# Optimization experiments

Measured on AMD Instinct MI355X. Metric: run time of the kernel, lower is better.

## Reference

```python
import math
import jax, jax.numpy as jnp
from jax import lax

D_MODEL = 1024
BATCH = 32
SEQ = 256
DEPTH = 2
DEC_BATCH = 2
DEC_SEQ = 4096
PAST_LEN = 256

GRID_W = 64
N_GROUPS = 4
GROUP_W = D_MODEL // N_GROUPS
D_MIX = N_GROUPS * GROUP_W
HEAD_DIM = 64
N_HEADS_GROUP = GROUP_W // HEAD_DIM
N_SEGMENTS = 10
W_IN_COLS = N_SEGMENTS * GROUP_W
CONV_K = 31
NA_WIN_R = 8
NA_WIN_C = 16
DIFF_SUB = HEAD_DIM // 2
ROPE_BASE = 10000.0
CHUNK = 128
Q_BLOCK = 128
PEER_HEADS = 8
PEER_NKEYS = 128
PEER_EXPERTS = PEER_NKEYS * PEER_NKEYS
PEER_DKEY = 256
PEER_TOPK = 16
TOKEN_BLOCK = 128
EPS = 1e-6
NEG = -1e30


def rms_norm(x, g):
    xf = x.astype(jnp.float32)
    y = xf * lax.rsqrt(jnp.mean(xf * xf, axis=-1, keepdims=True) + EPS)
    return (y * g.astype(jnp.float32)).astype(x.dtype)


def layer_norm(x, g, b):
    xf = x.astype(jnp.float32)
    mu = jnp.mean(xf, axis=-1, keepdims=True)
    xc = xf - mu
    y = xc * lax.rsqrt(jnp.mean(xc * xc, axis=-1, keepdims=True) + EPS)
    return (y * g.astype(jnp.float32) + b.astype(jnp.float32)).astype(x.dtype)


def adaln(cond, w_mod, b_mod):
    m = jax.nn.silu(cond) @ w_mod + b_mod
    return tuple(jnp.split(m[:, None, :], 6, axis=-1))


def split_heads(x):
    B, L, _ = x.shape
    return x.reshape(B, L, N_HEADS_GROUP, HEAD_DIM).transpose(0, 2, 1, 3)


def merge_heads(x):
    B, H, L, d = x.shape
    return x.transpose(0, 2, 1, 3).reshape(B, L, H * d)


def rope_1d(x, pos):
    half = x.shape[-1] // 2
    inv = ROPE_BASE ** (-jnp.arange(half, dtype=jnp.float32) / half)
    ang = pos[:, None] * inv[None, :]
    cos = jnp.cos(ang).astype(x.dtype)
    sin = jnp.sin(ang).astype(x.dtype)
    x1, x2 = x[..., :half], x[..., half:]
    return jnp.concatenate([x1 * cos - x2 * sin, x1 * sin + x2 * cos], axis=-1)


def axial_rope(x):
    t = jnp.arange(x.shape[-2])
    rows = (t // GRID_W).astype(jnp.float32)
    cols = (t % GRID_W).astype(jnp.float32)
    h = x.shape[-1] // 2
    return jnp.concatenate([rope_1d(x[..., :h], rows), rope_1d(x[..., h:], cols)], axis=-1)


def sweep_queries(fn, *qs):
    B, H, L, _ = qs[0].shape
    nb = L // Q_BLOCK
    blocks = tuple(q.reshape(B, H, nb, Q_BLOCK, q.shape[-1]).transpose(2, 0, 1, 3, 4) for q in qs)
    out = lax.map(lambda qb: fn(*qb), blocks)
    return out.transpose(1, 2, 0, 3, 4).reshape(B, H, L, out.shape[-1])


def softmax_attend(q, k, v):
    scale = q.shape[-1] ** -0.5
    def blk(qb):
        s = jnp.einsum('bhqd,bhkd->bhqk', qb, k).astype(jnp.float32) * scale
        p = jax.nn.softmax(s, axis=-1)
        return jnp.einsum('bhqk,bhkd->bhqd', p.astype(v.dtype), v)
    return sweep_queries(blk, q)


def diff_attend(q1, q2, k1, k2, v, lam):
    scale = DIFF_SUB ** -0.5
    def blk(q1b, q2b):
        s1 = jnp.einsum('bhqd,bhkd->bhqk', q1b, k1).astype(jnp.float32) * scale
        s2 = jnp.einsum('bhqd,bhkd->bhqk', q2b, k2).astype(jnp.float32) * scale
        a = jax.nn.softmax(s1, axis=-1) - lam * jax.nn.softmax(s2, axis=-1)
        return jnp.einsum('bhqk,bhkd->bhqd', a.astype(v.dtype), v)
    return sweep_queries(blk, q1, q2)


def neighbourhood_attend(q, k, v, ck, cv, rel_bias):
    B, H, S, d = q.shape
    rows = S // GRID_W
    wr = min(NA_WIN_R, rows)
    r = jnp.arange(rows)
    r0 = jnp.clip(r - wr // 2, 0, rows - wr)
    row_idx = r0[:, None] + jnp.arange(wr)[None, :]
    dr = row_idx - r[:, None]
    c = jnp.arange(GRID_W)
    c0 = jnp.clip(c - NA_WIN_C // 2, 0, GRID_W - NA_WIN_C)
    in_win = (c[None, :] >= c0[:, None]) & (c[None, :] < c0[:, None] + NA_WIN_C)
    dc_idx = jnp.clip(c[None, :] - c[:, None] + NA_WIN_C - 1, 0, 2 * NA_WIN_C - 2)
    rb = rel_bias[:, dr + NA_WIN_R - 1]
    bias = jnp.take(rb, dc_idx, axis=-1).transpose(0, 1, 3, 2, 4)
    qg = q.reshape(B, H, rows, GRID_W, d)
    kg = k.reshape(B, H, rows, GRID_W, d)[:, :, row_idx]
    vg = v.reshape(B, H, rows, GRID_W, d)[:, :, row_idx]
    scale = d ** -0.5
    s_loc = jnp.einsum('bhrqd,bhrwkd->bhrqwk', qg, kg).astype(jnp.float32) * scale + bias[None].astype(jnp.float32)
    s_loc = jnp.where(in_win[:, None, :], s_loc, NEG)
    s_ctx = jnp.einsum('bhrqd,bhmd->bhrqm', qg, ck).astype(jnp.float32) * scale
    n_loc = wr * GRID_W
    s = jnp.concatenate([s_loc.reshape(B, H, rows, GRID_W, n_loc), s_ctx], axis=-1)
    p = jax.nn.softmax(s, axis=-1).astype(v.dtype)
    p_loc = p[..., :n_loc].reshape(B, H, rows, GRID_W, wr, GRID_W)
    o = (jnp.einsum('bhrqwk,bhrwkd->bhrqd', p_loc, vg)
         + jnp.einsum('bhrqm,bhmd->bhrqd', p[..., n_loc:], cv))
    return o.reshape(B, H, S, d)


def conv_module(a, gate, w, b, ln_g, ln_b):
    y = a * jax.nn.sigmoid(gate)
    y = lax.conv_general_dilated(y, w[:, None, :], window_strides=(1,), padding='SAME',
                                 dimension_numbers=('NWC', 'WIO', 'NWC'),
                                 feature_group_count=GROUP_W) + b
    return jax.nn.silu(layer_norm(y, ln_g, ln_b))


def chunk_gmlp(u, v, ln_g, ln_b, ws, bs):
    u = jax.nn.gelu(u)
    v = layer_norm(jax.nn.gelu(v), ln_g, ln_b)
    B, L, _ = v.shape
    vg = v.reshape(B, L // CHUNK, CHUNK, N_HEADS_GROUP, GROUP_W // N_HEADS_GROUP)
    s = jnp.einsum('gij,bnjgc->bnigc', ws, vg) + bs.T[None, None, :, :, None]
    return u * s.reshape(B, L, GROUP_W)


def peer_ffn(h, wq, sub_keys, pu, pv):
    B, L, D = h.shape
    hb = h.reshape((B * L) // TOKEN_BLOCK, TOKEN_BLOCK, D)
    def blk(xb):
        q = (xb @ wq).reshape(TOKEN_BLOCK, PEER_HEADS, 2, PEER_DKEY // 2)
        s = jnp.einsum('thpk,pnk->thpn', q, sub_keys).astype(jnp.float32)
        sv, si = lax.top_k(s, PEER_TOPK)
        cand_s = (sv[:, :, 0, :, None] + sv[:, :, 1, None, :]).reshape(TOKEN_BLOCK, PEER_HEADS, PEER_TOPK * PEER_TOPK)
        cand_i = (si[:, :, 0, :, None] * PEER_NKEYS + si[:, :, 1, None, :]).reshape(TOKEN_BLOCK, PEER_HEADS, PEER_TOPK * PEER_TOPK)
        top_s, pos = lax.top_k(cand_s, PEER_TOPK)
        eidx = jnp.take_along_axis(cand_i, pos, axis=-1)
        g = jax.nn.softmax(top_s, axis=-1)
        a = jnp.einsum('thkd,td->thk', pu[eidx], xb)
        w = (jax.nn.gelu(a.astype(jnp.float32)) * g).astype(xb.dtype)
        return jnp.einsum('thk,thkd->td', w, pv[eidx])
    return lax.map(blk, hb).reshape(B, L, D)


def trunk_layer(x, mod, p, lam_init, ctx_kv=None):
    latent = ctx_kv is not None
    B, L, _ = x.shape
    sh1, sc1, g1, sh2, sc2, g2 = mod
    h = rms_norm(x, p['norm1']) * (1 + sc1) + sh1
    parts = jnp.split(h @ p['w_in'], N_SEGMENTS, axis=-1)
    conv_o = conv_module(parts[0], parts[1], p['conv_w'], p['conv_b'], p['conv_ln_g'], p['conv_ln_b'])
    nq = rms_norm(split_heads(parts[2]), p['na_qn'])
    nk = rms_norm(split_heads(parts[3]), p['na_kn'])
    nv = split_heads(parts[4])
    if latent:
        na_o = neighbourhood_attend(nq, nk, nv, ctx_kv[0], ctx_kv[1], p['na_bias'])
    else:
        na_o = softmax_attend(nq, nk, nv)
    sub = (B, N_HEADS_GROUP, L, 2, DIFF_SUB)
    dq = rms_norm(split_heads(parts[5]).reshape(sub), p['diff_qn'])
    dk = rms_norm(split_heads(parts[6]).reshape(sub), p['diff_kn'])
    dv = split_heads(parts[7])
    dq1, dq2, dk1, dk2 = dq[..., 0, :], dq[..., 1, :], dk[..., 0, :], dk[..., 1, :]
    if latent:
        ck, cv = ctx_kv[2], ctx_kv[3]
        dq1, dq2 = axial_rope(dq1), axial_rope(dq2)
        dk1 = jnp.concatenate([axial_rope(dk1), ck[..., :DIFF_SUB]], axis=2)
        dk2 = jnp.concatenate([axial_rope(dk2), ck[..., DIFF_SUB:]], axis=2)
        dvals = jnp.concatenate([dv, cv], axis=2)
    else:
        dvals = dv
    dl = p['diff_lambda'].astype(jnp.float32)
    lam = jnp.exp(jnp.sum(dl[0] * dl[1])) - jnp.exp(jnp.sum(dl[2] * dl[3])) + lam_init
    diff_o = diff_attend(dq1, dq2, dk1, dk2, dvals, lam)
    diff_o = rms_norm(diff_o, p['diff_subln']) * (1.0 - lam_init)
    gm_o = chunk_gmlp(parts[8], parts[9], p['gmlp_ln_g'], p['gmlp_ln_b'], p['gmlp_ws'], p['gmlp_bs'])
    mixed = jnp.concatenate([conv_o, merge_heads(na_o), merge_heads(diff_o), gm_o], axis=-1) @ p['w_out']
    x = x + g1 * mixed
    h2 = rms_norm(x, p['norm2']) * (1 + sc2) + sh2
    x = x + g2 * peer_ffn(h2, p['peer_wq'], p['peer_sub_keys'], p['peer_u'], p['peer_v'])
    if latent:
        return x, None
    dk_flat = dk.reshape(B, N_HEADS_GROUP, L, HEAD_DIM)
    return x, (jnp.stack([nk, nv], axis=1), jnp.stack([dk_flat, dv], axis=1))


def setup_inputs(seed: int = 0) -> dict:
    key = jax.random.key(seed)
    ks = iter(jax.random.split(key, 40))
    def nrm(shape, s):
        return jax.random.normal(next(ks), shape, jnp.float32) * s
    cache_shape = (DEC_BATCH, DEPTH, 2, N_HEADS_GROUP, PAST_LEN, HEAD_DIM)
    return {
        'x_prompt': nrm((BATCH, SEQ, D_MODEL), 1.0),
        'x_sample': nrm((DEC_BATCH, DEC_SEQ, D_MODEL), 1.0),
        'cache_na_kv': nrm(cache_shape, 1.0),
        'cache_diff_kv': nrm(cache_shape, 1.0),
        'c': nrm((DEC_BATCH, D_MODEL), 1.0),
        'c_ctx': nrm((D_MODEL,), 1.0),
        'w_mod': nrm((DEPTH, D_MODEL, 6 * D_MODEL), 0.5 * D_MODEL ** -0.5),
        'b_mod': nrm((DEPTH, 6 * D_MODEL), 0.02),
        'norm1_g': 1.0 + nrm((DEPTH, D_MODEL), 0.1),
        'norm2_g': 1.0 + nrm((DEPTH, D_MODEL), 0.1),
        'w_in': nrm((DEPTH, D_MODEL, W_IN_COLS), D_MODEL ** -0.5),
        'conv_w': nrm((DEPTH, CONV_K, GROUP_W), CONV_K ** -0.5),
        'conv_b': nrm((DEPTH, GROUP_W), 0.02),
        'conv_ln_g': 1.0 + nrm((DEPTH, GROUP_W), 0.1),
        'conv_ln_b': nrm((DEPTH, GROUP_W), 0.02),
        'na_qn_g': 1.0 + nrm((DEPTH, HEAD_DIM), 0.1),
        'na_kn_g': 1.0 + nrm((DEPTH, HEAD_DIM), 0.1),
        'na_rel_bias': nrm((DEPTH, N_HEADS_GROUP, 2 * NA_WIN_R - 1, 2 * NA_WIN_C - 1), 0.1),
        'diff_qn_g': 1.0 + nrm((DEPTH, DIFF_SUB), 0.1),
        'diff_kn_g': 1.0 + nrm((DEPTH, DIFF_SUB), 0.1),
        'diff_lambda': nrm((DEPTH, 4, DIFF_SUB), 0.1),
# ... rest of the reference not shown
```

## Files before the change

### kernel.hip

```cpp
#include <hip/hip_runtime.h>
#include <hip/hip_cooperative_groups.h>
#include <cstdio>
namespace cg = cooperative_groups;

#define DI __device__ __forceinline__
typedef unsigned short u16;
typedef unsigned int u32;
using bf16x8 = __attribute__((ext_vector_type(8))) short;
using f32x16 = __attribute__((ext_vector_type(16))) float;
using u32x4 = __attribute__((ext_vector_type(4))) unsigned;
using u32x2 = __attribute__((ext_vector_type(2))) unsigned;
#define MFMA32(a, b, c) __builtin_amdgcn_mfma_f32_32x32x16_bf16((a), (b), (c), 0, 0, 0)

#ifndef PROBE_EPI4
#define PROBE_EPI4 1
#endif
#ifndef PROBE_EPI2
#define PROBE_EPI2 1
#endif
#ifndef EXTRA_SYNCS
#define EXTRA_SYNCS 0
#endif
#ifndef DUP_PHASE
#define DUP_PHASE -1
// ... 238 lines not shown
      wsp<u16>(p, OFF_CKD)[i] = (u16)f2bf(p.in[3][sk]);
      wsp<u16>(p, OFF_CVD)[dv] = (u16)f2bf(p.in[3][sv]);
    }
  }
  if (bid == (nb > 1 ? 1 : 0)) {
    for (int i = tid; i < 512; i += 256) {
      int pos = i >> 3, k = i & 7;
      const float invs[8] = {1.0f, 0.31622776601683794f, 0.1f, 0.031622776601683794f, 0.01f, 0.0031622776601683794f, 0.001f, 0.00031622776601683794f};
      float inv = invs[0];
#pragma unroll
      for (int q = 1; q < 8; ++q) inv = (k == q) ? invs[q] : inv;
      float ang = (float)pos * inv;
      float rev = ang * 0.15915494309189535f;
      rev = rev - floorf(rev);
      wsp<float>(p, OFF_ROPE)[i * 2 + 0] = __builtin_amdgcn_cosf(rev);
      wsp<float>(p, OFF_ROPE)[i * 2 + 1] = __builtin_amdgcn_sinf(rev);
    }
  }
}

DI void phase_norm(const Params& p, int l, int which) {
  const int tid = tid_opaque(), lane = tid & 63;
  const int gw = blockIdx.x * 4 + (tid >> 6), nw = gridDim.x * 4;
  const float* gam = p.in[which == 0 ? 8 : 9] + l * 1024;
  u16* H = wsp<u16>(p, OFF_H);
  for (int tb = gw; tb < T; tb += nw * 4) {
    float4 v[4][4];
    float ss[4];
#pragma unroll
    for (int u = 0; u < 4; ++u) {
      const int t = tb + u * nw;
      if (t < T) {
        const float* xr = (which == 0) ? xin_row(p, l, t) : wsp<float>(p, OFF_XMID) + (size_t)t * 1024;
#pragma unroll
        for (int i = 0; i < 4; ++i) v[u][i] = *(const float4*)(xr + i * 256 + lane * 4);
      } else {
#pragma unroll
        for (int i = 0; i < 4; ++i) v[u][i] = make_float4(0.f, 0.f, 0.f, 0.f);
      }
    }
#pragma unroll
    for (int u = 0; u < 4; ++u) {
      float s = 0.f;
#pragma unroll
      for (int i = 0; i < 4; ++i) s += v[u][i].x * v[u][i].x + v[u][i].y * v[u][i].y + v[u][i].z * v[u][i].z + v[u][i].w * v[u][i].w;
      ss[u] = wave_sum(s);
    }
#pragma unroll
    for (int u = 0; u < 4; ++u) {
      const int t = tb + u * nw;
      if (t < T) {
        const float* md = wsp<float>(p, OFF_MOD) + (size_t)(l * 3 + mod_row(t)) * 6144 + (which == 0 ? 0 : 3072);
        const float rs = rsqrtf(ss[u] * (1.f / 1024.f) + EPS);
#pragma unroll
        for (int i = 0; i < 4; ++i) {
          int n = i * 256 + lane * 4;
          float4 g = *(const float4*)(gam + n), sh = *(const float4*)(md + n), sc = *(const float4*)(md + 1024 + n);
          float o0 = v[u][i].x * rs * g.x * (1.f + sc.x) + sh.x;
          float o1 = v[u][i].y * rs * g.y * (1.f + sc.y) + sh.y;
          float o2 = v[u][i].z * rs * g.z * (1.f + sc.z) + sh.z;
          float o3 = v[u][i].w * rs * g.w * (1.f + sc.w) + sh.w;
          u32x2 o; o[0] = pack2(o0, o1); o[1] = pack2(o2, o3);
          *(u32x2*)(H + (size_t)t * 1024 + n) = o;
        }
      }
    }
  }
}

struct GemmPre { u32x4 ra[4], rb[4]; };
DI void gemm_prefetch(const int tid, const u16* A, const u16* Bt, int K, int m0, int n0, GemmPre& pre) {
  const int lrow = tid >> 3, lkc = (tid & 7) * 8;
  const u16* ag = A + (size_t)(m0 + lrow) * K + lkc;
  const u16* bg = Bt + (size_t)(n0 + lrow) * K + lkc;
#pragma unroll
  for (int i = 0; i < 4; ++i) { pre.ra[i] = *(const u32x4*)(ag + (size_t)i * 32 * K); pre.rb[i] = *(const u32x4*)(bg + (size_t)i * 32 * K); }
}
template <bool PRE = false>
DI void gemm_main(const int tid, const u16* A, const u16* Bt, int K, int m0, int n0, u16* sm, f32x16 (&acc)[2][2], int lda = 0, int ldb = 0, const GemmPre* pre = nullptr) {
  if (lda == 0) lda = K;
  if (ldb == 0) ldb = K;
  const int lane = tid & 63, w = tid >> 6, r = lane & 31, h = lane >> 5;
  const int wm = w >> 1, wn = w & 1;
  const int lrow = tid >> 3, lkc = (tid & 7) * 8;
  const u16* ag = A + (size_t)(m0 + lrow) * lda + lkc;
  const u16* bg = Bt + (size_t)(n0 + lrow) * ldb + lkc;
  u32x4 ra[4], rb[4];
#pragma unroll
  for (int a = 0; a < 2; ++a)
#pragma unroll
    for (int b = 0; b < 2; ++b)
#pragma unroll
      for (int i = 0; i < 16; ++i) acc[a][b][i] = 0.f;
  __syncthreads();
  if (PRE) {
#pragma unroll
    for (int i = 0; i < 4; ++i) { ra[i] = pre->ra[i]; rb[i] = pre->rb[i]; }
  } else {
#pragma unroll
    for (int i = 0; i < 4; ++i) { ra[i] = *(const u32x4*)(ag + (size_t)i * 32 * lda); rb[i] = *(const u32x4*)(bg + (size_t)i * 32 * ldb); }
  }
#pragma unroll
  for (int i = 0; i < 4; ++i) {
    *(u32x4*)(sm + (lrow + 32 * i) * 72 + lkc) = ra[i];
    *(u32x4*)(sm + 9216 + (lrow + 32 * i) * 72 + lkc) = rb[i];
  }
  __syncthreads();
  const int nk = K >> 6;
#pragma nounroll
  for (int kt = 0; kt < nk; ++kt) {
    const bool more = (kt + 1 < nk);
    if (more) {
#pragma unroll
      for (int i = 0; i < 4; ++i) {
        ra[i] = *(const u32x4*)(ag + (size_t)i * 32 * lda + (kt + 1) * 64);
        rb[i] = *(const u32x4*)(bg + (size_t)i * 32 * ldb + (kt + 1) * 64);
      }
    }
    const u16* sa = sm + (kt & 1) * 18432;
    const u16* sb = sa + 9216;
    {
      bf16x8 af[4][2], bfr[4][2];
#pragma unroll
      for (int ks = 0; ks < 4; ++ks) {
#pragma unroll
        for (int mt = 0; mt < 2; ++mt) af[ks][mt] = *(const bf16x8*)(sa + (wm * 64 + mt * 32 + r) * 72 + ks * 16 + 8 * h);
#pragma unroll
        for (int nt = 0; nt < 2; ++nt) bfr[ks][nt] = *(const bf16x8*)(sb + (wn * 64 + nt * 32 + r) * 72 + ks * 16 + 8 * h);
      }
      __builtin_amdgcn_sched_barrier(0);
#pragma unroll
      for (int ks = 0; ks < 4; ++ks)
#pragma unroll
        for (int mt = 0; mt < 2; ++mt)
#pragma unroll
          for (int nt = 0; nt < 2; ++nt) acc[mt][nt] = MFMA32(af[ks][mt], bfr[ks][nt], acc[mt][nt]);
      __builtin_amdgcn_sched_barrier(0);
    }
    if (more) {
      u16* da = sm + ((kt + 1) & 1) * 18432;
#pragma unroll
      for (int i = 0; i < 4; ++i) {
        *(u32x4*)(da + (lrow + 32 * i) * 72 + lkc) = ra[i];
        *(u32x4*)(da + 9216 + (lrow + 32 * i) * 72 + lkc) = rb[i];
      }
    }
    __syncthreads();
  }
}

template <int STRIDE = 129>
DI void acc_to_lds(const int tid, const f32x16 (&acc)[2][2], float* Ct) {
  const int lane = tid & 63, w = tid >> 6, r = lane & 31, h = lane >> 5;
  const int wm = w >> 1, wn = w & 1;
#pragma unroll
  for (int mt = 0; mt < 2; ++mt)
#pragma unroll
    for (int nt = 0; nt < 2; ++nt)
#pragma unroll
      for (int i = 0; i < 16; ++i) Ct[(wm * 64 + mt * 32 + crow(i, h)) * STRIDE + wn * 64 + nt * 32 + r] = acc[mt][nt][i];
}

DI void fusedwq_item(const Params& p, int item, unsigned char* smem) {
  const int tid = tid_opaque();
  const int l = item >> 7, hp = (item >> 3) & 15, dc = item & 7;
  const u16* A = wsp<u16>(p, OFF_SUBK) + (size_t)(l * 2 + (hp & 1)) * 128 * 128;
  const u16* Bt = wsp<u16>(p, OFF_WQB) + (size_t)l * 1024 * 2048 + hp * 128;
  f32x16 acc[2][2];
  gemm_main(tid, A, Bt, 128, 0, dc * 128, (u16*)smem, acc, 128, 2048);
  acc_to_lds<132>(tid, acc, (float*)smem);
  __syncthreads();
  const float* Ct = (const float*)smem;
  u16* dst = wsp<u16>(p, OFF_WTQ) + (size_t)l * 2048 * 1024 + (size_t)(hp * 128) * 1024 + dc * 128;
  const int c = (tid & 31) * 4;
#pragma unroll
  for (int it = 0; it < 16; ++it) {
    const int row = it * 8 + (tid >> 5);
    const float4 cv = *(const float4*)(Ct + row * 132 + c);
    u32x2 o; o[0] = pack2(cv.x, cv.y); o[1] = pack2(cv.z, cv.w);
    *(u32x2*)(dst + (size_t)row * 1024 + c) = o;
  }
  __syncthreads();
}

DI void epi_proj(const int tid, const Params& p, int l, int m0, int ntile, const float* Ct) {
  const int row = tid >> 1, ch = tid & 1;
  const int t = m0 + row;
  const int seg = ntile >> 1, half = ntile & 1;
  const float* cr = Ct + row * 129 + ch * 64;
  const int path = (t >= TP) ? 1 : 0;
  int b, pos, L;
  if (!path) { b = t >> 8; pos = t & 255; L = 256; } else { b = (t - TP) >> 12; pos = (t - TP) & 4095; L = 4096; }
  const int head = half * 2 + ch;
  const int cs = half * 128 + ch * 64;
  const size_t pbase = (size_t)path * 2097152;
  const size_t hm = pbase + ((size_t)(b * 4 + head) * L + pos) * 64;
  const size_t vt = pbase + ((size_t)(b * 4 + head) * 64) * L + pos;
  if (seg == 0 || seg == 1) {
    u16* dst = wsp<u16>(p, seg == 0 ? OFF_CONVA : OFF_CONVG) + (size_t)t * 256 + cs;
#pragma unroll
    for (int c8 = 0; c8 < 8; ++c8) { float v[8];
#pragma unroll
      for (int j = 0; j < 8; ++j) v[j] = cr[c8 * 8 + j];
      st8(dst + c8 * 8, v); }
  } else if (seg == 8 || seg == 9) {
    u16* dst = wsp<u16>(p, seg == 8 ? OFF_GU : OFF_GV) + (size_t)t * 256 + cs;
#pragma unroll
    for (int c8 = 0; c8 < 8; ++c8) { float v[8];
#pragma unroll
      for (int j = 0; j < 8; ++j) v[j] = gelu_f(cr[c8 * 8 + j]);
      st8(dst + c8 * 8, v); }
  } else if (seg == 2 || seg == 3) {
    float ss = 0.f;
#pragma unroll
    for (int j = 0; j < 64; ++j) ss += cr[j] * cr[j];
    const float rs = rsqrtf(ss * (1.f / 64.f) + EPS);
    const float* g = p.in[seg == 2 ? 15 : 16] + l * 64;
    u16* dst = wsp<u16>(p, seg == 2 ? OFF_QNA : OFF_KNA) + hm;
    float* okv = p.out + OUT_NAKV + (((((size_t)b * 2 + l) * 2 + 0) * 4 + head) * 256 + pos) * 64;
    const bool wkv = (seg == 3) && !path;
#pragma unroll
    for (int c8 = 0; c8 < 8; ++c8) { float v[8];
#pragma unroll
      for (int j = 0; j < 8; ++j) v[j] = cr[c8 * 8 + j] * rs * g[c8 * 8 + j];
      st8(dst + c8 * 8, v);
      if (wkv) { *(float4*)(okv + c8 * 8) = make_float4(v[0], v[1], v[2], v[3]); *(float4*)(okv + c8 * 8 + 4) = make_float4(v[4], v[5], v[6], v[7]); } }
  } else if (seg == 4 || seg == 7) {
    u16* dst = wsp<u16>(p, seg == 4 ? OFF_VNAT : OFF_VDT) + vt;
    float* okv = p.out + (seg == 4 ? OUT_NAKV : OUT_DKV) + (((((size_t)b * 2 + l) * 2 + 1) * 4 + head) * 256 + pos) * 64;
#pragma unroll
    for (int c8 = 0; c8 < 8; ++c8) { float v[8];
#pragma unroll
      for (int j = 0; j < 8; ++j) { v[j] = cr[c8 * 8 + j]; dst[(size_t)(c8 * 8 + j) * L] = (u16)f2bf(v[j]); }
      if (!path) { *(float4*)(okv + c8 * 8) = make_float4(v[0], v[1], v[2], v[3]); *(float4*)(okv + c8 * 8 + 4) = make_float4(v[4], v[5], v[6], v[7]); } }
  } else {
    const float* g = p.in[seg == 5 ? 18 : 19] + l * 32;
    u16* dst = wsp<u16>(p, seg == 5 ? OFF_QD : OFF_KD) + hm;
    float* okv = p.out + OUT_DKV + (((((size_t)b * 2 + l) * 2 + 0) * 4 + head) * 256 + pos) * 64;
    const bool wkv = (seg == 6) && !path;
    const float* rope = wsp<float>(p, OFF_ROPE);
    const int grow = pos >> 6, gcol = pos & 63;
#pragma unroll
    for (int sub = 0; sub < 2; ++sub) {
      float ss = 0.f;
#pragma unroll
      for (int j = 0; j < 32; ++j) ss += cr[sub * 32 + j] * cr[sub * 32 + j];
      const float rs = rsqrtf(ss * (1.f / 32.f) + EPS);
#pragma unroll
      for (int ps = 0; ps < 2; ++ps) {
        float x1[8], x2[8];
#pragma unroll
        for (int i = 0; i < 8; ++i) {
          x1[i] = cr[sub * 32 + ps * 16 + i] * rs * g[ps * 16 + i];
          x2[i] = cr[sub * 32 + ps * 16 + 8 + i] * rs * g[ps * 16 + 8 + i];
        }
        if (wkv) {
          float* o = okv + sub * 32 + ps * 16;
          *(float4*)(o) = make_float4(x1[0], x1[1], x1[2], x1[3]); *(float4*)(o + 4) = make_float4(x1[4], x1[5], x1[6], x1[7]);
          *(float4*)(o + 8) = make_float4(x2[0], x2[1], x2[2], x2[3]); *(float4*)(o + 12) = make_float4(x2[4], x2[5], x2[6], x2[7]);
        }
        if (path) {
          const float* rp = rope + (size_t)((ps == 0 ? grow : gcol) * 8) * 2;
#pragma unroll
          for (int i = 0; i < 8; ++i) {
            float c = rp[i * 2], s = rp[i * 2 + 1];
            float a1 = x1[i] * c - x2[i] * s, a2 = x1[i] * s + x2[i] * c;
            x1[i] = a1; x2[i] = a2;
          }
        }
        st8(dst + sub * 32 + ps * 16, x1);
        st8(dst + sub * 32 + ps * 16 + 8, x2);
      }
    }
  }
}

DI void phase_proj(const Params& p, int l, unsigned char* smem) {
  const int tid = tid_opaque();
  const u16* A = wsp<u16>(p, OFF_H);
  const u16* Bt = wsp<u16>(p, OFF_WTIN) + (size_t)l * 2560 * 1024;
  GemmPre pre;
  gemm_prefetch(tid, A, Bt, 1024, ((int)blockIdx.x / 20) * 128, ((int)blockIdx.x % 20) * 128, pre);
  for (int tile = blockIdx.x; tile < 128 * 20; tile += gridDim.x) {
    int mt = tile / 20, nt = tile % 20;
    f32x16 acc[2][2];
    gemm_main<true>(tid, A, Bt, 1024, mt * 128, nt * 128, (u16*)smem, acc, 0, 0, &pre);
    { const int nx = tile + gridDim.x; if (nx < 128 * 20) gemm_prefetch(tid, A, Bt, 1024, (nx / 20) * 128, (nx % 20) * 128, pre); }
    acc_to_lds(tid, acc, (float*)smem);
    __syncthreads();
    epi_proj(tid, p, l, mt * 128, nt, (const float*)smem);
#if PROBE_EPI2 > 1
    asm volatile("" ::: "memory");
    epi_proj(tid, p, l, mt * 128, nt, (const float*)smem);
#endif
  }
}

template <int MODE>
DI void attn_item(const Params& p, int l, int item, unsigned char* smem) {
  constexpr bool LAT = (MODE == 1 || MODE == 3);
  constexpr bool DIFF = (MODE >= 2);
  constexpr int NS = DIFF ? 2 : 1;
  const int tid = tid_opaque(), lane = tid & 63, w = tid >> 6, r = lane & 31, h = lane >> 5;
  u16* sK = (u16*)smem;
  u16* sV = sK + 64 * 72;
  float* sBias = (float*)(smem + 18432);
  u16* sO = (u16*)(smem + 18432 + 2048) + w * 32 * 72;
  int bh, L, path, qpos0;
  if (LAT) { bh = item >> 5; qpos0 = (item & 31) * 128; L = 4096; path = 1; }
  else { bh = item >> 1; qpos0 = (item & 1) * 128; L = 256; path = 0; }
  const int b = bh >> 2, hd = bh & 3;
  const size_t pbase = (size_t)path * 2097152;
  const u16* Qb = wsp<u16>(p, DIFF ? OFF_QD : OFF_QNA) + pbase + ((size_t)bh * L) * 64;
  const u16* Kb = wsp<u16>(p, DIFF ? OFF_KD : OFF_KNA) + pbase + ((size_t)bh * L) * 64;
  const u16* Vb = wsp<u16>(p, DIFF ? OFF_VDT : OFF_VNAT) + pbase + (size_t)bh * 64 * L;
  const u16* CK = wsp<u16>(p, DIFF ? OFF_CKD : OFF_CKNA) + ((size_t)((b * 2 + l) * 4 + hd) * 256) * 64;
  const u16* CV = wsp<u16>(p, DIFF ? OFF_CVD : OFF_CVNA) + ((size_t)((b * 2 + l) * 4 + hd) * 64) * 256;
  const int qpos = qpos0 + w * 32 + r;
  bf16x8 qf[4];
#pragma unroll
  for (int ks = 0; ks < 4; ++ks) qf[ks] = *(const bf16x8*)(Qb + (size_t)qpos * 64 + ks * 16 + 8 * h);
  const int qr = qpos >> 6, qc = qpos & 63;
  const int r0q = clampi(qr - 4, 0, 56), c0q = clampi(qc - 8, 0, 48);
  int rlo = 0, nloc = L / 64;
  if (MODE == 1) { int ra = qpos0 >> 6; rlo = clampi(ra - 4, 0, 56); int rhi = clampi(ra + 1 - 4, 0, 56) + 7; nloc = rhi - rlo + 1; }
  const int nctx = LAT ? 4 : 0;
  const int ntiles = nctx + nloc;
  const float scale = DIFF ? 0.17677669529663687f : 0.125f;
  if (MODE == 1) { for (int i = tid; i < 465; i += 256) sBias[i] = p.in[17][(size_t)(l * 4 + hd) * 465 + i]; }

  u32x4 rk[2], rv[2];
  auto gl = [&](int ti) {
    const u16* ks_; const u16* vs_; int vstr;
    if (LAT && ti < 4) { ks_ = CK + (size_t)ti * 64 * 64; vs_ = CV + ti * 64; vstr = 256; }
    else { int j = ti - nctx; int kp = (MODE == 1) ? (rlo + j) * 64 : j * 64; ks_ = Kb + (size_t)kp * 64; vs_ = Vb + kp; vstr = L; }
#pragma unroll
    for (int i = 0; i < 2; ++i) {
      int c = tid + 256 * i;
      rk[i] = *(const u32x4*)(ks_ + c * 8);
      rv[i] = *(const u32x4*)(vs_ + (size_t)(c >> 3) * vstr + (c & 7) * 8);
    }
  };
  f32x16 o[NS][2];
  float m_[NS], l_[NS];
#pragma unroll
  for (int s = 0; s < NS; ++s) { m_[s] = -1e30f; l_[s] = 0.f;
#pragma unroll
    for (int dt = 0; dt < 2; ++dt)
#pragma unroll
      for (int i = 0; i < 16; ++i) o[s][dt][i] = 0.f; }

  gl(0);
#pragma nounroll
  for (int ti = 0; ti < ntiles; ++ti) {
    __syncthreads();
#pragma unroll
    for (int i = 0; i < 2; ++i) {
      int c = tid + 256 * i;
      *(u32x4*)(sK + (c >> 3) * 72 + (c & 7) * 8) = rk[i];
      *(u32x4*)(sV + (c >> 3) * 72 + (c & 7) * 8) = rv[i];
    }
    __syncthreads();
    if (ti + 1 < ntiles) gl(ti + 1);
    const bool local = (ti >= nctx);
    const int kr = rlo + (ti - nctx);
#pragma unroll
    for (int s = 0; s < NS; ++s) {
      f32x16 sc[2];
#pragma unroll
      for (int kt2 = 0; kt2 < 2; ++kt2)
#pragma unroll
        for (int i = 0; i < 16; ++i) sc[kt2][i] = 0.f;
      if (!DIFF) {
#pragma unroll
        for (int kt2 = 0; kt2 < 2; ++kt2) {
          bf16x8 kf[4];
#pragma unroll
          for (int ks = 0; ks < 4; ++ks) kf[ks] = *(const bf16x8*)(sK + (kt2 * 32 + r) * 72 + ks * 16 + 8 * h);
          __builtin_amdgcn_sched_barrier(0);
#pragma unroll
          for (int ks = 0; ks < 4; ++ks) sc[kt2] = MFMA32(kf[ks], qf[ks], sc[kt2]);
        }
      } else {
        bf16x8 kf[2][2];
#pragma unroll
        for (int kt2 = 0; kt2 < 2; ++kt2)
#pragma unroll
          for (int ks = 0; ks < 2; ++ks) kf[kt2][ks] = *(const bf16x8*)(sK + (kt2 * 32 + r) * 72 + (s * 2 + ks) * 16 + 8 * h);
        __builtin_amdgcn_sched_barrier(0);
#pragma unroll
        for (int ks = 0; ks < 2; ++ks)
#pragma unroll
          for (int kt2 = 0; kt2 < 2; ++kt2) sc[kt2] = MFMA32(kf[kt2][ks], qf[s * 2 + ks], sc[kt2]);
        __builtin_amdgcn_sched_barrier(0);
      }
      constexpr float KSC = (DIFF ? 0.17677669529663687f : 0.125f) * 1.4426950408889634f;
      float mx = -INFINITY;
      if (MODE == 1) {
#pragma unroll
        for (int kt2 = 0; kt2 < 2; ++kt2)
#pragma unroll
          for (int i = 0; i < 16; ++i) {
            float v = sc[kt2][i] * KSC;
            if (local) {
              int kc = kt2 * 32 + crow(i, h);
              bool valid = (kr >= r0q) && (kr < r0q + 8) && (kc >= c0q) && (kc < c0q + 16);
              int bi = valid ? ((kr - qr + 7) * 31 + (kc - qc + 15)) : 0;
              float bv = sBias[bi];
              v = valid ? v + bv * 1.4426950408889634f : -INFINITY;
            }
            sc[kt2][i] = v;
            mx = fmaxf(mx, v);
          }
      } else {
#pragma unroll
        for (int kt2 = 0; kt2 < 2; ++kt2)
#pragma unroll
          for (int i = 0; i < 16; ++i) mx = fmaxf(mx, sc[kt2][i]);
        mx *= KSC;
      }
      mx = fmaxf(mx, __shfl_xor(mx, 32));
      const float mn = fmaxf(m_[s], mx);
      const float alpha = __builtin_amdgcn_exp2f(m_[s] - mn);
      const bool resc = (mn != m_[s]);
      m_[s] = mn;
      float ls = 0.f;
      if (MODE == 1) {
#pragma unroll
        for (int kt2 = 0; kt2 < 2; ++kt2)
#pragma unroll
          for (int i = 0; i < 16; ++i) { float e = __builtin_amdgcn_exp2f(sc[kt2][i] - mn); sc[kt2][i] = e; ls += e; }
      } else {
        f32x2_t ls2 = {0.f, 0.f};
        const f32x2_t k2 = {KSC, KSC}, mn2 = {-mn, -mn};
#pragma unroll
        for (int kt2 = 0; kt2 < 2; ++kt2)
#pragma unroll
          for (int i = 0; i < 16; i += 2) {
            f32x2_t a = {sc[kt2][i], sc[kt2][i + 1]};
            a = __builtin_elementwise_fma(a, k2, mn2);
            f32x2_t e = {__builtin_amdgcn_exp2f(a[0]), __builtin_amdgcn_exp2f(a[1])};
            sc[kt2][i] = e[0]; sc[kt2][i + 1] = e[1];
            ls2 += e;
          }
        ls = ls2[0] + ls2[1];
      }
      l_[s] = l_[s] * alpha + ls;
      if (__any(resc)) {
#pragma unroll
        for (int dt = 0; dt < 2; ++dt)
#pragma unroll
          for (int i = 0; i < 16; ++i) o[s][dt][i] *= alpha;
      }
#pragma unroll
      for (int kt2 = 0; kt2 < 2; ++kt2)
#pragma unroll
        for (int st = 0; st < 2; ++st) {
          u32x4 pk;
#pragma unroll
          for (int j = 0; j < 4; ++j) pk[j] = pack2(sc[kt2][8 * st + 2 * j], sc[kt2][8 * st + 2 * j + 1]);
          bf16x8 pf = __builtin_bit_cast(bf16x8, pk);
          const int koff = kt2 * 32 + 16 * st + 4 * h;
#pragma unroll
          for (int dt = 0; dt < 2; ++dt) {
            u32x2 lo = *(const u32x2*)(sV + (dt * 32 + r) * 72 + koff);
            u32x2 hi = *(const u32x2*)(sV + (dt * 32 + r) * 72 + koff + 8);
            u32x4 vv; vv[0] = lo[0]; vv[1] = lo[1]; vv[2] = hi[0]; vv[3] = hi[1];
            o[s][dt] = MFMA32(__builtin_bit_cast(bf16x8, vv), pf, o[s][dt]);
          }
        }
    }
  }
  float inv[NS];
#pragma unroll
  for (int s = 0; s < NS; ++s) { float lt = l_[s] + __shfl_xor(l_[s], 32); inv[s] = 1.f / lt; }
  if (!DIFF) {
#pragma unroll
    for (int dt = 0; dt < 2; ++dt)
#pragma unroll
      for (int i = 0; i < 16; ++i) sO[r * 72 + dt * 32 + crow(i, h)] = (u16)f2bf(o[0][dt][i] * inv[0]);
  } else {
    const float lam_init = 0.8f - 0.6f * __expf(-0.3f * (float)l);
    const float* dl = p.in[20] + l * 128;
    float s01 = 0.f, s23 = 0.f;
    for (int i = 0; i < 32; ++i) { s01 += dl[i] * dl[32 + i]; s23 += dl[64 + i] * dl[96 + i]; }
    const float lam = __expf(s01) - __expf(s23) + lam_init;
    const float* sg = p.in[21] + l * 64;
    float ss = 0.f;
#pragma unroll
    for (int dt = 0; dt < 2; ++dt)
#pragma unroll
      for (int i = 0; i < 16; ++i) { float v = o[0][dt][i] * inv[0] - lam * o[NS - 1][dt][i] * inv[NS - 1]; o[0][dt][i] = v; ss += v * v; }
    ss += __shfl_xor(ss, 32);
    const float rs = rsqrtf(ss * (1.f / 64.f) + EPS) * (1.f - lam_init);
#pragma unroll
    for (int dt = 0; dt < 2; ++dt)
#pragma unroll
      for (int i = 0; i < 16; ++i) { int d = dt * 32 + crow(i, h); sO[r * 72 + d] = (u16)f2bf(o[0][dt][i] * rs * sg[d]); }
  }
  __syncthreads();
  {
    u16* mix = wsp<u16>(p, OFF_MIX);
    const int tok0 = path * TP + b * L + qpos0 + w * 32;
    const int colb = (DIFF ? 512 : 256) + hd * 64;
#pragma unroll
    for (int i = 0; i < 4; ++i) {
      int c = lane + 64 * i, q = c >> 3, dc = c & 7;
      u32x4 v = *(const u32x4*)(sO + q * 72 + dc * 8);
      *(u32x4*)(mix + (size_t)(tok0 + q) * 1024 + colb + dc * 8) = v;
    }
  }
  __syncthreads();
}

DI void conv_item(const Params& p, int l, int item, unsigned char* smem) {
  const int tid = tid_opaque(), lane = tid & 63, w = tid >> 6;
  float* y = (float*)smem;
  const int t0 = item * 32;
  int L, pos0, tseq0;
  if (t0 < TP) { L = 256; pos0 = t0 & 255; tseq0 = t0 - pos0; } else { L = 4096; pos0 = (t0 - TP) & 4095; tseq0 = t0 - pos0; }
  const u16* ca = wsp<u16>(p, OFF_CONVA);
  const u16* cgp = wsp<u16>(p, OFF_CONVG);
  const int c = tid;
  for (int j = 0; j < 62; ++j) {
    int pos = pos0 - 15 + j;
    float v = 0.f;
    if (pos >= 0 && pos < L) {
      size_t idx = (size_t)(tseq0 + pos) * 256 + c;
      v = bf1(ca[idx]) * sigmoid_f(bf1(cgp[idx]));
    }
    y[j * 256 + c] = v;
  }
  float wv[31];
  const float* cw = p.in[11] + (size_t)l * 31 * 256 + c;
#pragma unroll
  for (int k = 0; k < 31; ++k) wv[k] = cw[k * 256];
  const float bias = p.in[12][l * 256 + c];
  float acc[32];
  __syncthreads();
#pragma unroll
  for (int i = 0; i < 32; ++i) {
    float a = bias;
#pragma unroll
    for (int k = 0; k < 31; ++k) a += y[(i + k) * 256 + c] * wv[k];
    acc[i] = a;
  }
  __syncthreads();
#pragma unroll
  for (int i = 0; i < 32; ++i) y[i * 256 + c] = acc[i];
  __syncthreads();
  const float* lg = p.in[13] + l * 256;
  const float* lb = p.in[14] + l * 256;
  u16* mix = wsp<u16>(p, OFF_MIX);
#pragma nounroll
  for (int ii = 0; ii < 8; ++ii) {
    int i = w * 8 + ii;
    float v[4]; float s = 0.f;
#pragma unroll
    for (int q = 0; q < 4; ++q) { v[q] = y[i * 256 + lane + 64 * q]; s += v[q]; }
    s = wave_sum(s);
    float mu = s * (1.f / 256.f);
    float vs = 0.f;
#pragma unroll
    for (int q = 0; q < 4; ++q) { float d = v[q] - mu; vs += d * d; }
    vs = wave_sum(vs);
    float rs = rsqrtf(vs * (1.f / 256.f) + EPS);
#pragma unroll
    for (int q = 0; q < 4; ++q) {
      int cc = lane + 64 * q;
      float z = (v[q] - mu) * rs * lg[cc] + lb[cc];
      mix[(size_t)(t0 + i) * 1024 + cc] = (u16)f2bf(z * sigmoid_f(z));
    }
  }
  __syncthreads();
}

DI void gmlp_item(const Params& p, int l, int item, unsigned char* smem) {
  const int tid = tid_opaque(), lane = tid & 63, w = tid >> 6, r = lane & 31, h = lane >> 5;
  const int n = item >> 2, g = item & 3;
  const int t0 = n * 128;
  u16* vnT = (u16*)smem;
  float* smu = (float*)(smem + 17408);
  float* srs = smu + 128;
  const u16* gv = wsp<u16>(p, OFF_GV);
  const u16* gu = wsp<u16>(p, OFF_GU);
  if (tid < 128) {
    const u16* rowp = gv + (size_t)(t0 + tid) * 256;
    float s = 0.f;
    for (int q = 0; q < 32; ++q) {
      u32x4 v = *(const u32x4*)(rowp + q * 8);
#pragma unroll
      for (int j = 0; j < 4; ++j) s += bf_lo(v[j]) + bf_hi(v[j]);
    }
    float mu = s * (1.f / 256.f);
    float vs = 0.f;
    for (int q = 0; q < 32; ++q) {
      u32x4 v = *(const u32x4*)(rowp + q * 8);
#pragma unroll
      for (int j = 0; j < 4; ++j) { float a = bf_lo(v[j]) - mu, bq = bf_hi(v[j]) - mu; vs += a * a + bq * bq; }
    }
    smu[tid] = mu; srs[tid] = rsqrtf(vs * (1.f / 256.f) + EPS);
  }
  __syncthreads();
  {
    const int j = tid & 127, chalf = tid >> 7;
    const float mu = smu[j], rs = srs[j];
    const u16* rowp = gv + (size_t)(t0 + j) * 256 + g * 64 + chalf * 32;
    const float* lg = p.in[22] + l * 256 + g * 64 + chalf * 32;
    const float* lb = p.in[23] + l * 256 + g * 64 + chalf * 32;
#pragma unroll
    for (int q = 0; q < 4; ++q) {
      u32x4 v = *(const u32x4*)(rowp + q * 8);
#pragma unroll
      for (int jj = 0; jj < 4; ++jj) {
        int c0 = q * 8 + jj * 2;
        float a = (bf_lo(v[jj]) - mu) * rs * lg[c0] + lb[c0];
        float bq = (bf_hi(v[jj]) - mu) * rs * lg[c0 + 1] + lb[c0 + 1];
        vnT[(chalf * 32 + c0) * 136 + j] = (u16)f2bf(a);
        vnT[(chalf * 32 + c0 + 1) * 136 + j] = (u16)f2bf(bq);
      }
    }
  }
  __syncthreads();
  f32x16 acc[2];
#pragma unroll
  for (int nt = 0; nt < 2; ++nt)
#pragma unroll
    for (int i = 0; i < 16; ++i) acc[nt][i] = 0.f;
  const u16* wsg = wsp<u16>(p, OFF_GWS) + ((size_t)(l * 4 + g) * 128 + w * 32 + r) * 128;
#pragma unroll
  for (int ks = 0; ks < 8; ++ks) {
    bf16x8 a = *(const bf16x8*)(wsg + ks * 16 + 8 * h);
#pragma unroll
    for (int nt = 0; nt < 2; ++nt) {
      bf16x8 bq = *(const bf16x8*)(vnT + (nt * 32 + r) * 136 + ks * 16 + 8 * h);
      acc[nt] = MFMA32(a, bq, acc[nt]);
    }
  }
  const float* bs = p.in[25] + (size_t)(l * 4 + g) * 128;
  u16* mix = wsp<u16>(p, OFF_MIX);
#pragma unroll
  for (int nt = 0; nt < 2; ++nt)
#pragma unroll
    for (int i = 0; i < 16; ++i) {
      int ir = w * 32 + crow(i, h), cc = nt * 32 + r;
      float u = bf1(gu[(size_t)(t0 + ir) * 256 + g * 64 + cc]);
      mix[(size_t)(t0 + ir) * 1024 + 768 + g * 64 + cc] = (u16)f2bf(u * (acc[nt][i] + bs[ir]));
    }
  __syncthreads();
}

DI void phase_mix(const Params& p, int l, unsigned char* smem, int rep = 0) {
  int* ctr = wsp<int>(p, OFF_CTR) + l + 2 * rep;
  int* sitem = (int*)(smem + SMEM_BYTES - 16);
  while (true) {
    __syncthreads();
    if (threadIdx.x == 0) *sitem = atomicAdd(ctr, 1);
    __syncthreads();
    const int item = *sitem;
    __syncthreads();
    if (item >= (l == 0 ? 3104 : 2560)) break;
    if (item < 256) { if (MIXMASK & 1) attn_item<3>(p, l, item, smem); }
    else if (item < 512) { if (MIXMASK & 2) attn_item<1>(p, l, item - 256, smem); }
    else if (item < 768) { if (MIXMASK & 4) attn_item<2>(p, l, item - 512, smem); }
    else if (item < 1024) { if (MIXMASK & 8) attn_item<0>(p, l, item - 768, smem); }
    else if (item < 1536) { if (MIXMASK & 16) gmlp_item(p, l, item - 1024, smem); }
    else if (item < 2048) { if (MIXMASK & 32) conv_item(p, l, item - 1536, smem); }
    else if (item < 2560) {
      const int q = item - 2048, tab = q >> 8, row0 = l * 16384 + (q & 255) * 64;
      quant_rows64(p.in[tab == 0 ? 29 : 30], p.ws + (tab == 0 ? OFF_PU : OFF_PV), wsp<float>(p, tab == 0 ? OFF_SU : OFF_SV), row0);
    } else if (item < 2816) {
      fusedwq_item(p, item - 2560, smem);
    } else {
#pragma nounroll
      for (int j = 0; j < 4; ++j) {
        const int tt = (item - 2816) * 4 + j;
        const int ti = tt < 512 ? 1280 + tt : 640 + (tt - 512);
        transpose_item(p, ti, (float*)smem);
      }
    }
  }
}

DI void phase_outproj(const Params& p, int l, unsigned char* smem) {
  const int tid = tid_opaque(), lane = tid & 63, w = tid >> 6, r = lane & 31, h = lane >> 5;
  const int wm = w >> 1, wn = w & 1;
  const u16* A = wsp<u16>(p, OFF_MIX);
  const u16* Bt = wsp<u16>(p, OFF_WTOUT) + (size_t)l * 1024 * 1024;
  float* xmid = wsp<float>(p, OFF_XMID);
  GemmPre pre;
  gemm_prefetch(tid, A, Bt, 1024, ((int)blockIdx.x >> 3) * 128, ((int)blockIdx.x & 7) * 128, pre);
  for (int tile = blockIdx.x; tile < 128 * 8; tile += gridDim.x) {
    int mt_ = tile >> 3, nt_ = tile & 7;
    const int m0 = mt_ * 128, n0 = nt_ * 128;
    f32x16 acc[2][2];
    gemm_main<true>(tid, A, Bt, 1024, m0, n0, (u16*)smem, acc, 0, 0, &pre);
    { const int nx = tile + gridDim.x; if (nx < 128 * 8) gemm_prefetch(tid, A, Bt, 1024, (nx >> 3) * 128, (nx & 7) * 128, pre); }
    const float* g1 = wsp<float>(p, OFF_MOD) + (size_t)(l * 3 + mod_row(m0)) * 6144 + 2048;
    acc_to_lds<132>(tid, acc, (float*)smem);
    __syncthreads();
    {
      const float* Ct = (const float*)smem;
      const int c = (tid & 31) * 4;
      const float4 gv = *(const float4*)(g1 + n0 + c);
#pragma unroll
      for (int it = 0; it < 16; ++it) {
        const int row = it * 8 + (tid >> 5), m = m0 + row;
        const float4 cv = *(const float4*)(Ct + row * 132 + c);
        const float4 xv = *(const float4*)(xin_row(p, l, m) + n0 + c);
        *(float4*)(xmid + (size_t)m * 1024 + n0 + c) = make_float4(xv.x + gv.x * cv.x, xv.y + gv.y * cv.y, xv.z + gv.z * cv.z, xv.w + gv.w * cv.w);
      }
    }
  }
}

DI void ins16(float (&Lst)[16], float key) {
#pragma unroll
  for (int j = 15; j >= 1; --j) Lst[j] = __builtin_amdgcn_fmed3f(key, Lst[j - 1], Lst[j]);
  Lst[0] = fmaxf(key, Lst[0]);
}

DI void phase_peerq(const Params& p, int l, unsigned char* smem) {
  const int tid = tid_opaque(), lane = tid & 63, w = tid >> 6, r = lane & 31, h = lane >> 5;
  const int wm = w >> 1, wn = w & 1;
  const u16* A = wsp<u16>(p, OFF_H);
  const u16* Bt = wsp<u16>(p, OFF_WTQ) + (size_t)l * 2048 * 1024;
  u16* sQ = (u16*)smem;
  u16* sS = sQ + 128 * 136;
  float* Ct = (float*)smem;
  u32* tmpl = (u32*)(smem + 66048);
  float* ltmp = wsp<float>(p, OFF_LTMP) + (size_t)blockIdx.x * 4096;
  GemmPre pre;
  gemm_prefetch(tid, A, Bt, 1024, ((int)blockIdx.x >> 3) * 128, (((int)blockIdx.x & 7) * 2) * 128, pre);
  for (int item = blockIdx.x; item < 1024; item += gridDim.x) {
    const int m0 = (item >> 3) * 128, hd = item & 7;
#pragma nounroll
    for (int pp = 0; pp < 2; ++pp) {
      f32x16 acc[2][2];
      gemm_main<true>(tid, A, Bt, 1024, m0, (hd * 2 + pp) * 128, (u16*)smem, acc, 0, 0, &pre);
      {
        const int nitem = pp == 0 ? item : item + (int)gridDim.x, npp = pp ^ 1;
        if (nitem < 1024) gemm_prefetch(tid, A, Bt, 1024, (nitem >> 3) * 128, ((nitem & 7) * 2 + npp) * 128, pre);
      }
      acc_to_lds(tid, acc, Ct);
      __syncthreads();
      const int row = tid & 127, half = tid >> 7;
      float Lc[16];
#pragma unroll
      for (int j = 0; j < 16; ++j) Lc[j] = -INFINITY;
#pragma nounroll
      for (int j0 = 0; j0 < 64; j0 += 8) {
#pragma unroll
        for (int jj = 0; jj < 8; ++jj) {
          int j = j0 + jj;
          float v = Ct[row * 129 + half * 64 + j];
          float key = __uint_as_float((__float_as_uint(v) & 0xffffff80u) | (u32)(half * 64 + j));
          ins16(Lc, key);
        }
      }
      if (half == 1) {
#pragma unroll
        for (int j = 0; j < 16; ++j) tmpl[row * 16 + j] = __float_as_uint(Lc[j]);
      }
      __syncthreads();
      if (half == 0) {
#pragma unroll
        for (int j = 0; j < 16; ++j) ins16(Lc, __uint_as_float(tmpl[row * 16 + j]));
#pragma unroll
        for (int j = 0; j < 16; j += 4) *(float4*)(ltmp + (pp * 128 + row) * 16 + j) = make_float4(Lc[j], Lc[j + 1], Lc[j + 2], Lc[j + 3]);
      }
    }
    __syncthreads();
    u32* lists = (u32*)smem;
    if (tid < 128) {
// ... 336 lines not shown
```

Before: 1.826 ms.

## Double-buffer attention K/V tiles in LDS and prefetch two tiles ahead

The attention item loop now keeps two LDS buffers for K/V. While the current tile is computed, the next tile is stored into the other buffer and a global load is issued two tiles ahead, so each iteration needs one barrier instead of two. The QK^T fragment loads are also restructured: the sched_barrier fences are removed so each LDS read interleaves with its MFMA. This doubles the LDS footprint of the attention stage, which may reduce occupancy, and shifts the bias/output LDS offsets.

```diff
diff --git a/kernel.hip b/kernel.hip
--- a/kernel.hip
+++ b/kernel.hip
@@ -564,10 +564,9 @@
   constexpr bool DIFF = (MODE >= 2);
   constexpr int NS = DIFF ? 2 : 1;
   const int tid = tid_opaque(), lane = tid & 63, w = tid >> 6, r = lane & 31, h = lane >> 5;
-  u16* sK = (u16*)smem;
-  u16* sV = sK + 64 * 72;
-  float* sBias = (float*)(smem + 18432);
-  u16* sO = (u16*)(smem + 18432 + 2048) + w * 32 * 72;
+  u16* sKV = (u16*)smem;
+  float* sBias = (float*)(smem + 36864);
+  u16* sO = (u16*)(smem + 36864 + 2048) + w * 32 * 72;
   int bh, L, path, qpos0;
   if (LAT) { bh = item >> 5; qpos0 = (item & 31) * 128; L = 4096; path = 1; }
   else { bh = item >> 1; qpos0 = (item & 1) * 128; L = 256; path = 0; }
@@ -613,48 +612,51 @@
       for (int i = 0; i < 16; ++i) o[s][dt][i] = 0.f; }
 
   gl(0);
+  __syncthreads();
+#pragma unroll
+  for (int i = 0; i < 2; ++i) {
+    int c = tid + 256 * i;
+    *(u32x4*)(sKV + (c >> 3) * 72 + (c & 7) * 8) = rk[i];
+    *(u32x4*)(sKV + 4608 + (c >> 3) * 72 + (c & 7) * 8) = rv[i];
+  }
+  if (ntiles > 1) gl(1);
+  __syncthreads();
 #pragma nounroll
   for (int ti = 0; ti < ntiles; ++ti) {
-    __syncthreads();
-#pragma unroll
-    for (int i = 0; i < 2; ++i) {
-      int c = tid + 256 * i;
-      *(u32x4*)(sK + (c >> 3) * 72 + (c & 7) * 8) = rk[i];
-      *(u32x4*)(sV + (c >> 3) * 72 + (c & 7) * 8) = rv[i];
-    }
-    __syncthreads();
-    if (ti + 1 < ntiles) gl(ti + 1);
+    const u16* sK = sKV + (ti & 1) * 9216;
+    const u16* sV = sK + 4608;
+    if (ti + 1 < ntiles) {
+      u16* nK = sKV + ((ti + 1) & 1) * 9216;
+#pragma unroll
+      for (int i = 0; i < 2; ++i) {
+        int c = tid + 256 * i;
+        *(u32x4*)(nK + (c >> 3) * 72 + (c & 7) * 8) = rk[i];
+        *(u32x4*)(nK + 4608 + (c >> 3) * 72 + (c & 7) * 8) = rv[i];
+      }
+    }
+    if (ti + 2 < ntiles) gl(ti + 2);
     const bool local = (ti >= nctx);
     const int kr = rlo + (ti - nctx);
 #pragma unroll
     for (int s = 0; s < NS; ++s) {
       f32x16 sc[2];
 #pragma unroll
-      for (int kt2 = 0; kt2 < 2; ++kt2)
+      for (int kt2 = 0; kt2 < 2; ++kt2) {
 #pragma unroll
         for (int i = 0; i < 16; ++i) sc[kt2][i] = 0.f;
-      if (!DIFF) {
-#pragma unroll
-        for (int kt2 = 0; kt2 < 2; ++kt2) {
-          bf16x8 kf[4];
-#pragma unroll
-          for (int ks = 0; ks < 4; ++ks) kf[ks] = *(const bf16x8*)(sK + (kt2 * 32 + r) * 72 + ks * 16 + 8 * h);
-          __builtin_amdgcn_sched_barrier(0);
-#pragma unroll
-          for (int ks = 0; ks < 4; ++ks) sc[kt2] = MFMA32(kf[ks], qf[ks], sc[kt2]);
+        if (!DIFF) {
+#pragma unroll
+          for (int ks = 0; ks < 4; ++ks) {
+            bf16x8 a = *(const bf16x8*)(sK + (kt2 * 32 + r) * 72 + ks * 16 + 8 * h);
+            sc[kt2] = MFMA32(a, qf[ks], sc[kt2]);
+          }
+        } else {
+#pragma unroll
+          for (int ks = 0; ks < 2; ++ks) {
+            bf16x8 a = *(const bf16x8*)(sK + (kt2 * 32 + r) * 72 + (s * 2 + ks) * 16 + 8 * h);
+            sc[kt2] = MFMA32(a, qf[s * 2 + ks], sc[kt2]);
+          }
         }
-      } else {
-        bf16x8 kf[2][2];
-#pragma unroll
-        for (int kt2 = 0; kt2 < 2; ++kt2)
-#pragma unroll
-          for (int ks = 0; ks < 2; ++ks) kf[kt2][ks] = *(const bf16x8*)(sK + (kt2 * 32 + r) * 72 + (s * 2 + ks) * 16 + 8 * h);
-        __builtin_amdgcn_sched_barrier(0);
-#pragma unroll
-        for (int ks = 0; ks < 2; ++ks)
-#pragma unroll
-          for (int kt2 = 0; kt2 < 2; ++kt2) sc[kt2] = MFMA32(kf[kt2][ks], qf[s * 2 + ks], sc[kt2]);
-        __builtin_amdgcn_sched_barrier(0);
       }
       constexpr float KSC = (DIFF ? 0.17677669529663687f : 0.125f) * 1.4426950408889634f;
       float mx = -INFINITY;
@@ -732,6 +734,7 @@
           }
         }
     }
+    __syncthreads();
   }
   float inv[NS];
 #pragma unroll
```

Result: no change. 1.810 ms (-0.9%).
